# Performance work log

Hardware: AMD Instinct MI355X
Metric: run time of the kernel (lower is better)

## Reference

```python
import jax
import jax.numpy as jnp
from jax import lax

D_MODEL = 1024
BATCH = 4
SEQ = 8192
DEPTH = 2

CTX_LEN = 256
GRID_W = 64
N_BRANCH = 3
BRANCH_W = 512
MLA_HEADS = 8
MLA_NOPE = 64
MLA_ROPE = 32
MLA_QK = MLA_NOPE + MLA_ROPE
MLA_V = BRANCH_W // MLA_HEADS
MLA_Q_LORA = 256
MLA_KV_LORA = 128
GLA_HEADS = 4
GLA_DK = (D_MODEL // 2) // GLA_HEADS
GLA_DV = BRANCH_W // GLA_HEADS
GLA_GATE_RANK = 16
GLA_GATE_NORMALIZER = 16.0
RET_HEADS = 4
RET_DK = BRANCH_W // RET_HEADS
RET_DV = BRANCH_W // RET_HEADS
D_FF = 2816
CONV_W = 3
CHUNK = 64
Q_BLOCK = 128
ROPE_THETA = 10000.0
RET_THETA = 10000.0
EPS = 1e-6
F32 = jnp.float32

IN_LAYOUT = (
    ('mla_q', MLA_Q_LORA),
    ('mla_kv', MLA_KV_LORA),
    ('mla_kr', MLA_ROPE),
    ('gla_q', GLA_HEADS * GLA_DK),
    ('gla_k', GLA_HEADS * GLA_DK),
    ('gla_v', GLA_HEADS * GLA_DV),
    ('gla_g', GLA_HEADS * GLA_DV),
    ('gla_rf', GLA_GATE_RANK),
    ('gla_rb', GLA_GATE_RANK),
    ('ret_q', RET_HEADS * RET_DK),
    ('ret_k', RET_HEADS * RET_DK),
    ('ret_v', RET_HEADS * RET_DV),
    ('ret_g', RET_HEADS * RET_DV),
    ('gate_mla', D_MODEL),
    ('gate_gla', D_MODEL),
    ('gate_ret', D_MODEL),
)
N_IN = sum(width for _, width in IN_LAYOUT)
CTX_SIDE = ('mla_kv', 'mla_kr', 'gla_k', 'gla_v', 'gla_rf', 'gla_rb', 'ret_k', 'ret_v')
QUERY_SIDE = ('mla_q', 'gla_q', 'gla_g', 'ret_q', 'ret_g', 'gate_mla', 'gate_gla', 'gate_ret')


def rms_norm(x, w=None):
    x32 = x.astype(F32)
    y = x32 * lax.rsqrt(jnp.mean(x32 * x32, axis=-1, keepdims=True) + EPS)
    if w is not None:
        y = y * w.astype(F32)
    return y.astype(x.dtype)


def modulate(x, shift, scale):
    return x * (1 + scale) + shift


def split_heads(t, n_heads):
    b, s, _ = t.shape
    return t.reshape(b, s, n_heads, -1).transpose(0, 2, 1, 3)


def merge_heads(t):
    b, h, s, d = t.shape
    return t.transpose(0, 2, 1, 3).reshape(b, s, h * d)


def in_proj(a, w, names):
    out, start = {}, 0
    for name, width in IN_LAYOUT:
        if name in names:
            out[name] = a @ w[:, start:start + width]
        start += width
    return out


def rope_tables(pos, dim, theta):
    inv = theta ** (-jnp.arange(dim // 2, dtype=F32) * 2.0 / dim)
    ang = pos.astype(F32)[:, None] * inv[None, :]
    return jnp.cos(ang), jnp.sin(ang)


def retention_tables(pos):
    inv = 1.0 / (RET_THETA ** jnp.linspace(0.0, 1.0, RET_DK // 2, dtype=F32))
    ang = pos.astype(F32)[:, None] * inv[None, :]
    return jnp.cos(ang), jnp.sin(ang)


def rotate_half(x, cos, sin):
    n = x.shape[-1] // 2
    x1, x2 = x[..., :n], x[..., n:]
    return jnp.concatenate([x1 * cos - x2 * sin, x1 * sin + x2 * cos], axis=-1).astype(x.dtype)


def axial_rope(x, tabs):
    cos_r, sin_r, cos_c, sin_c = tabs
    half = x.shape[-1] // 2
    return jnp.concatenate([rotate_half(x[..., :half], cos_r, sin_r),
                            rotate_half(x[..., half:], cos_c, sin_c)], axis=-1)


def mla_rope(t, tabs):
    if tabs is None:
        return t
    return jnp.concatenate([t[..., :MLA_NOPE], axial_rope(t[..., MLA_NOPE:], tabs)], axis=-1)


def mla_queries(cq, q_norm_a, w_qb, q_norm, tabs):
    q = split_heads(rms_norm(cq, q_norm_a) @ w_qb, MLA_HEADS)
    return mla_rope(rms_norm(q, q_norm), tabs)


def mla_keys_values(ckv, kr, kv_norm_a, w_kvb, k_norm, tabs):
    kv = split_heads(rms_norm(ckv, kv_norm_a) @ w_kvb, MLA_HEADS)
    b, h, t, _ = kv.shape
    k_rope = jnp.broadcast_to(kr[:, None], (b, h, t, MLA_ROPE))
    k = rms_norm(jnp.concatenate([kv[..., :MLA_NOPE], k_rope], axis=-1), k_norm)
    return mla_rope(k, tabs), kv[..., MLA_NOPE:]


def attend(q, k, v):
    s = jnp.einsum('bhqd,bhkd->bhqk', q, k, preferred_element_type=F32) * (MLA_QK ** -0.5)
    p = jax.nn.softmax(s, axis=-1).astype(v.dtype)
    return jnp.einsum('bhqk,bhkd->bhqd', p, v)


def blocked_attend(q, k, v):
    b, h, s, d = q.shape
    qb = jnp.moveaxis(q.reshape(b, h, s // Q_BLOCK, Q_BLOCK, d), 2, 0)
    ob = lax.map(lambda qi: attend(qi, k, v), qb)
    return jnp.moveaxis(ob, 0, 2).reshape(b, h, s, v.shape[-1])


def chunk_mask(inclusive):
    idx = jnp.arange(CHUNK)
    return idx[:, None] >= idx[None, :] if inclusive else idx[:, None] > idx[None, :]


def gla_chunk_scan(q, k, v, log_a, s0, inclusive):
    b_, h, t, dk = k.shape
    dv = v.shape[-1]
    n = t // CHUNK
    kc = k.reshape(b_, h, n, CHUNK, dk).astype(F32)
    vc = v.reshape(b_, h, n, CHUNK, dv).astype(F32)
    cum = jnp.cumsum(log_a.reshape(b_, h, n, CHUNK, dk).astype(F32), axis=3)
    cum_last = cum[:, :, :, -1]
    inc = jnp.einsum('bhnjd,bhnjv->bhndv', kc * jnp.exp(cum_last[:, :, :, None] - cum), vc)

    def step(s, xs):
        decay, u = xs
        return decay[..., None] * s + u, s

    s_final, s_start = lax.scan(step, s0, (jnp.moveaxis(jnp.exp(cum_last), 2, 0), jnp.moveaxis(inc, 2, 0)))
    if q is None:
        return None, s_final
    s_start = jnp.moveaxis(s_start, 0, 2)
    q_dec = q.reshape(b_, h, n, CHUNK, dk).astype(F32) * jnp.exp(cum)
    att = jnp.einsum('bhnid,bhnjd->bhnij', q_dec, kc * jnp.exp(-cum))
    att = jnp.where(chunk_mask(inclusive), att, 0.0)
    o = jnp.einsum('bhnij,bhnjv->bhniv', att, vc) + jnp.einsum('bhnid,bhndv->bhniv', q_dec, s_start)
    return o.reshape(b_, h, t, dv).astype(v.dtype), s_final


def ret_chunk_scan(q, k, v, log_g, s0, inclusive):
    b_, h, t, dk = k.shape
    dv = v.shape[-1]
    n = t // CHUNK
    idx = jnp.arange(CHUNK, dtype=F32)
    lg = log_g.astype(F32)
    kc = k.reshape(b_, h, n, CHUNK, dk).astype(F32)
    vc = v.reshape(b_, h, n, CHUNK, dv).astype(F32)
    zeta = jnp.exp((CHUNK - 1 - idx)[None, :] * lg[:, None])
    inc = jnp.einsum('bhnjd,bhnjv->bhndv', kc * zeta[None, :, None, :, None], vc)
    g_chunk = jnp.exp(CHUNK * lg)[None, :, None, None]

    def step(s, u):
        return g_chunk * s + u, s

    s_final, s_start = lax.scan(step, s0, jnp.moveaxis(inc, 2, 0))
    if q is None:
        return None, s_final
    s_start = jnp.moveaxis(s_start, 0, 2)
    mask = chunk_mask(inclusive)
    rel = jnp.where(mask, idx[:, None] - idx[None, :], 0.0)
    dmat = jnp.where(mask[None], jnp.exp(rel[None] * lg[:, None, None]), 0.0)
    xi = jnp.exp((idx + 1.0)[None, :] * lg[:, None])
    qc = q.reshape(b_, h, n, CHUNK, dk).astype(F32)
    att = jnp.einsum('bhnid,bhnjd->bhnij', qc, kc) * dmat[None, :, None]
    o = (jnp.einsum('bhnij,bhnjv->bhniv', att, vc)
         + jnp.einsum('bhnid,bhndv->bhniv', qc, s_start) * xi[None, :, None, :, None])
    return o.reshape(b_, h, t, dv).astype(v.dtype), s_final


def scan_both_directions(chunk_fn, q, k, v, dec_f, dec_b, s_f, s_b, per_token_decay):
    rev = lambda t: None if t is None else jnp.flip(t, axis=2)
    o_f, s_f = chunk_fn(q, k, v, dec_f, s_f, True)
    o_b, s_b = chunk_fn(rev(q), rev(k), rev(v), rev(dec_b) if per_token_decay else dec_b, s_b, False)
    o = None if q is None else o_f + rev(o_b)
    return o, s_f, s_b


def gla_log_decay(r, w2, b):
    return jax.nn.log_sigmoid((r @ w2 + b).astype(F32)) / GLA_GATE_NORMALIZER


def gated_head_norm(o, g, w):
    return merge_heads(rms_norm(o, w)).astype(g.dtype) * jax.nn.silu(g)


def gated_merge(ys, gs, b_gate, w_branch, w_out):
    out = None
    for n in range(N_BRANCH):
        term = jax.nn.sigmoid(gs[n] + b_gate[n]) * (ys[n] @ w_branch[n])
        out = term if out is None else out + term
    return out @ w_out


def token_mixers(a, ac, need_ctx, lat_tabs, ret_lat_tabs, ret_ctx_tabs, w_in, b_gate,
                 mla_q_norm_a, mla_w_qb, mla_kv_norm_a, mla_w_kvb, mla_q_norm, mla_k_norm,
                 gla_w_gk2, gla_b_gk, gla_o_norm, ret_decay, w_branch, w_out):
    bsz = a.shape[0]
    p = in_proj(a, w_in, CTX_SIDE + QUERY_SIDE)
    pc = in_proj(ac, w_in, CTX_SIDE + QUERY_SIDE if need_ctx else CTX_SIDE)

    k_c, v_c = mla_keys_values(pc['mla_kv'], pc['mla_kr'], mla_kv_norm_a, mla_w_kvb, mla_k_norm, None)
    k_l, v_l = mla_keys_values(p['mla_kv'], p['mla_kr'], mla_kv_norm_a, mla_w_kvb, mla_k_norm, lat_tabs)
    q_l = mla_queries(p['mla_q'], mla_q_norm_a, mla_w_qb, mla_q_norm, lat_tabs)
    y_mla = merge_heads(blocked_attend(q_l, jnp.concatenate([k_c, k_l], axis=2),
                                       jnp.concatenate([v_c, v_l], axis=2)))

    def gla_inputs(z, with_q):
        q = split_heads(z['gla_q'], GLA_HEADS) * (GLA_DK ** -0.5) if with_q else None
        k = split_heads(z['gla_k'], GLA_HEADS)
        v = split_heads(z['gla_v'], GLA_HEADS)
        la_f = split_heads(gla_log_decay(z['gla_rf'], gla_w_gk2[0], gla_b_gk[0]), GLA_HEADS)
        la_b = split_heads(gla_log_decay(z['gla_rb'], gla_w_gk2[1], gla_b_gk[1]), GLA_HEADS)
        return q, k, v, la_f, la_b

    zg = jnp.zeros((bsz, GLA_HEADS, GLA_DK, GLA_DV), F32)
    o_gc, sg_f, sg_b = scan_both_directions(gla_chunk_scan, *gla_inputs(pc, need_ctx), zg, zg, True)
    o_gl, _, _ = scan_both_directions(gla_chunk_scan, *gla_inputs(p, True), sg_f, sg_b, True)
    y_gla = gated_head_norm(o_gl, p['gla_g'], gla_o_norm)

    log_g = -jnp.exp(ret_decay.astype(F32))

    def ret_inputs(z, tabs, with_q):
        q = rotate_half(split_heads(z['ret_q'], RET_HEADS), *tabs) if with_q else None
        k = rotate_half(split_heads(z['ret_k'], RET_HEADS), *tabs) * (RET_DK ** -0.5)
        v = split_heads(z['ret_v'], RET_HEADS)
        return q, k, v

    zr = jnp.zeros((bsz, RET_HEADS, RET_DK, RET_DV), F32)
    o_rc, sr_f, sr_b = scan_both_directions(ret_chunk_scan, *ret_inputs(pc, ret_ctx_tabs, need_ctx),
                                            log_g[0], log_g[1], zr, zr, False)
    o_rl, _, _ = scan_both_directions(ret_chunk_scan, *ret_inputs(p, ret_lat_tabs, True),
                                      log_g[0], log_g[1], sr_f, sr_b, False)
    y_ret = gated_head_norm(o_rl, p['ret_g'], None)

    y = gated_merge((y_mla, y_gla, y_ret), (p['gate_mla'], p['gate_gla'], p['gate_ret']),
                    b_gate, w_branch, w_out)
    if not need_ctx:
        return y, None
    q_c = mla_queries(pc['mla_q'], mla_q_norm_a, mla_w_qb, mla_q_norm, None)
    y_c = gated_merge((merge_heads(attend(q_c, k_c, v_c)),
                       gated_head_norm(o_gc, pc['gla_g'], gla_o_norm),
                       gated_head_norm(o_rc, pc['ret_g'], None)),
                      (pc['gate_mla'], pc['gate_gla'], pc['gate_ret']), b_gate, w_branch, w_out)
    return y, y_c

# ... rest of the reference not shown
```

## Files before the change

kernel.hip:

```cpp
#include <hip/hip_runtime.h>
#include <hip/hip_bf16.h>
#include <hip/hip_cooperative_groups.h>
#include <cstdio>
#include <cstdint>
namespace cg = cooperative_groups;
#define DI __device__ __forceinline__
#define LAS __attribute__((address_space(3)))
namespace pg8 {
#define PG8_LAS __attribute__((address_space(3)))
typedef unsigned short bf16_t;
typedef short bf16x8 __attribute__((ext_vector_type(8)));
typedef float f32x4 __attribute__((ext_vector_type(4)));
typedef unsigned u32x4 __attribute__((ext_vector_type(4)));
constexpr int BM = 256, BK = 64, HALF = 128, HTB = HALF * BK * 2  , STAGE_BYTES = 8 * HTB, NXCD = 8, WGM = 8;

__host__ __device__ __forceinline__ int lds_byte(int r, int c) { const int st = (r >> 4) * 2 + (c >> 5), rr = r & 15, cc = c & 31, ob = rr * 64 + cc * 2; return st * 1024 + (ob ^ (((ob >> 9) & 1) << 5)); }
__host__ __device__ __forceinline__ void stage_rc(int b, int& R, int& C) { const int st = b / 1024, sb = b % 1024, swz = sb ^ (((sb >> 9) & 1) << 5); R = (st >> 1) * 16 + swz / 64; C = (st & 1) * 32 + (swz % 64) / 2; }
__host__ __device__ __forceinline__ int perm32(int rho) { const int n = rho >> 4, i = rho & 15; return 8 * (i >> 2) + 4 * n + (i & 3); }

struct Unit { int pm, pn; };
struct Gemm { const bf16_t* A; const bf16_t* Bt; int M, N, K, lda; };

struct StaticOrder {
    int nM, nN, nwg, G, c;
// ... 151 lines not shown
constexpr size_t WS_ROPE = al256(WS_QKM + 256);
constexpr size_t WS_ROT = al256(WS_ROPE + (size_t)192 * 8 * 8);
constexpr size_t WS_HC  = al256(WS_ROT + (size_t)8448 * 64 * 8);
constexpr size_t WS_WT  = al256(WS_HC + (size_t)TC * DM * 4);
constexpr size_t WT_IN = 0, WT_QB = WT_IN + (size_t)7680 * 1024, WT_KVB = WT_QB + (size_t)768 * 256, WT_BR = WT_KVB + (size_t)1024 * 128,
                 WT_OUT = WT_BR + (size_t)3 * 1024 * 512, WT_MIX_END = WT_OUT + (size_t)1024 * 1024;
constexpr size_t WT_F1 = 0, WT_F2 = (size_t)5632 * 1024, WT_FFN_END = WT_F2 + (size_t)1024 * 2816;
constexpr size_t WT_ELEMS = WT_MIX_END > WT_FFN_END ? WT_MIX_END : WT_FFN_END;
constexpr size_t WS_A   = al256(WS_WT + WT_ELEMS * 2);
constexpr size_t WS_SM  = al256(WS_A + (size_t)TA * 1024 * 2);
constexpr size_t WS_Q   = al256(WS_SM + (size_t)TA * 512 * 2);
constexpr size_t WS_R4  = al256(WS_Q + (size_t)TA * 768 * 2);
constexpr size_t WS_OF  = al256(WS_R4 + (size_t)TA * 3072 * 2);
constexpr size_t WS_OB  = al256(WS_OF + (size_t)TA * 1024 * 2);
constexpr size_t WS_END_MIX = al256(WS_OB + (size_t)TA * 1024 * 2);
constexpr size_t WS_K   = WS_OF;
constexpr size_t WS_V   = WS_OB;
constexpr size_t WS_G   = WS_SM;
constexpr size_t WS_U   = al256(WS_G + (size_t)TA * DFF * 2);
constexpr size_t WS_END_FFN = al256(WS_U + (size_t)132 * 6 * DFF * 4);
constexpr size_t WS_NEED = WS_END_MIX > WS_END_FFN ? WS_END_MIX : WS_END_FFN;
static_assert((size_t)TA * 768 * 2 <= (size_t)TA * 1024 * 2, "K/V overlay must fit in OF/OB");

constexpr int LDS_BYTES = 150 * 1024;
constexpr int LDS_BARW = LDS_BYTES - 16;

struct Params { const float* in[26]; float* out; unsigned char* ws; int ph_lo, ph_hi; };
enum { I_X = 0, I_C, I_CTX, I_CCTX, I_WADA, I_BADA, I_N1W, I_N2W, I_WIN, I_BGATE, I_QNA, I_WQB, I_KVNA, I_WKVB, I_QN, I_KN, I_GK2, I_BGK, I_GON, I_RDEC, I_WBR, I_WOUT, I_WF1, I_WDW, I_BDW, I_WF2 };

DI float bflo(unsigned w) { return __uint_as_float(w << 16); }
DI float bfhi(unsigned w) { return __uint_as_float(w & 0xffff0000u); }
DI float bf2f(bf16_t x) { return __uint_as_float((unsigned)x << 16); }
DI unsigned pk2(float lo, float hi) { unsigned r; asm volatile("v_cvt_pk_bf16_f32 %0, %1, %2" : "=v"(r) : "v"(lo), "v"(hi)); return r; }
DI bf16_t f2bf(float x) { return (bf16_t)(pk2(x, 0.f) & 0xffffu); }
DI float wave_sum(float v) {
#pragma unroll
    for (int o = 1; o < 64; o <<= 1) v += __shfl_xor(v, o);
    return v;
}
DI float sigmoidf_(float x) { return 1.f / (1.f + __expf(-x)); }
DI void unpack8(u32x4 w, float* f) { f[0] = bflo(w.x); f[1] = bfhi(w.x); f[2] = bflo(w.y); f[3] = bfhi(w.y); f[4] = bflo(w.z); f[5] = bfhi(w.z); f[6] = bflo(w.w); f[7] = bfhi(w.w); }
DI u32x4 pack8(const float* f) { u32x4 w; w.x = pk2(f[0], f[1]); w.y = pk2(f[2], f[3]); w.z = pk2(f[4], f[5]); w.w = pk2(f[6], f[7]); return w; }

DI void rowinfo(int m, int& b, int& pos, int& isctx) {
    if (m < TL) { b = m >> 13; pos = m & 8191; isctx = 0; } else { const int j = m - TL; b = j >> 8; pos = j & 255; isctx = 1; }
}

DI void phase_prologue(const Params& P, LAS unsigned char* lds) {
    const int tid = threadIdx.x, wave = tid >> 6, lane = tid & 63;
    LAS float* cond = (LAS float*)lds;
    LAS float* part = cond + 5 * 1024;
    const float* c = P.in[I_C]; const float* cc = P.in[I_CCTX];
    for (int i = tid; i < 5 * 1024; i += NTHREADS) { const int r = i >> 10, k = i & 1023; const float v = r < 4 ? c[r * 1024 + k] : cc[k]; cond[i] = v / (1.f + expf(-v)); }
    __syncthreads();
    float* MOD = (float*)(P.ws + WS_MOD);
// ... 253 lines not shown
        }
    }
    DI void operator()(const pg8::f32x4 (&acc)[2][2][4][2], const pg8::Unit& u, int wr, int wc, int fr, int fq) const {
#pragma unroll
        for (int ai = 0; ai < 2; ++ai)
#pragma unroll
            for (int m = 0; m < 4; ++m) { const int row = u.pm * 256 + ai * 128 + wr * 64 + m * 16 + fr;
#pragma unroll
                for (int bj = 0; bj < 2; ++bj) { const int col = u.pn * 256 + bj * 128 + wc * 32 + 8 * fq;
                    emit(row, col, acc[ai][bj][m][0], acc[ai][bj][m][1]); } }
    }
};

DI float dpp_ror1(float x) { return __int_as_float(__builtin_amdgcn_update_dpp(0, __float_as_int(x), 0x121, 0xf, 0xf, false)); }
DI float dpp_ror15(float x) { return __int_as_float(__builtin_amdgcn_update_dpp(0, __float_as_int(x), 0x12F, 0xf, 0xf, false)); }
DI float gelu_gate(float x, float u) { const float t2 = 1.5957691216057308f * (x + 0.044715f * x * x * x); return x / (1.f + __expf(-t2)) * u; }
struct EpiFfnConv {
    static constexpr bool PERM = true, AFTER_DRAIN = false;
    bf16_t* ACT; float* HALO; const float* wdw; const float* bdw; LAS float* X;
    DI void operator()(const pg8::f32x4 (&acc)[2][2][4][2], const pg8::Unit& u, int wr, int wc, int fr, int fq) const {
        const int ch = 128 * u.pn + 32 * wc + 8 * fq, xc = 32 * wc + 8 * fq;
        float w0[8], w1[8], w2[8], bb[8];
#pragma unroll
        for (int k = 0; k < 8; ++k) { w0[k] = wdw[ch + k]; w1[k] = wdw[DFF + ch + k]; w2[k] = wdw[2 * DFF + ch + k]; bb[k] = bdw[ch + k]; }
#pragma unroll
        for (int ai = 0; ai < 2; ++ai) {
            if (fr == 0) {
#pragma unroll
                for (int k = 0; k < 8; ++k) X[((ai * 2 + wr) * 2 + 0) * 128 + xc + k] = acc[ai][0][0][k >> 2][k & 3]; }
            if (fr == 15) {
#pragma unroll
// ... 25 lines not shown
                    const float gp = fr > 0 ? pa : pb, gn = fr < 15 ? na : nb;
                    const float x = w0[k] * gp + w1[k] * g + w2[k] * gn + bb[k];
                    xs[k] = x; o[k] = gelu_gate(x, up);
                }
                *(u32x4*)(ACT + (size_t)row * DFF + ch) = pack8(o);
                if (ai == 0 && m == 0 && wr == 0 && fr == 0 && !first_tile_row_is_seq_start) { float* h = HALO + ((size_t)u.pm * 6 + 0) * DFF + ch;
#pragma unroll
                    for (int k = 0; k < 8; ++k) { h[k] = acc[0][0][0][k >> 2][k & 3]; h[DFF + k] = xs[k]; h[2 * DFF + k] = acc[0][1][0][k >> 2][k & 3]; } }
                if (ai == 1 && m == 3 && wr == 1 && fr == 15 && !last_tile_row_is_seq_end) { float* h = HALO + ((size_t)u.pm * 6 + 3) * DFF + ch;
#pragma unroll
                    for (int k = 0; k < 8; ++k) { h[k] = acc[1][0][3][k >> 2][k & 3]; h[DFF + k] = xs[k]; h[2 * DFF + k] = acc[1][1][3][k >> 2][k & 3]; } }
            }
        }
    }
};
DI void phase_convfix(const Params& P, int l) {
    bf16_t* ACT = (bf16_t*)(P.ws + WS_G); const float* HALO = (const float*)(P.ws + WS_U);
    const float* wdw = P.in[I_WDW] + (size_t)l * 3 * DFF; const float* bdw = P.in[I_BDW] + (size_t)l * DFF; (void)bdw;
    const int total = 127 * DFF;
    for (int i = blockIdx.x * NTHREADS + threadIdx.x; i < total; i += gridDim.x * NTHREADS) {
        const int pm = i / DFF, c = i - pm * DFF;
        if ((pm & 31) == 31) continue;
        const float* hl = HALO + ((size_t)pm * 6 + 3) * DFF + c; const float* hf = HALO + ((size_t)(pm + 1) * 6 + 0) * DFF + c;
        const float g_last = hl[0], x_last = hl[DFF], u_last = hl[2 * DFF], g_first = hf[0], x_first = hf[DFF], u_first = hf[2 * DFF];
        ACT[(size_t)(pm * 256 + 255) * DFF + c] = f2bf(gelu_gate(x_last + wdw[2 * DFF + c] * g_first, u_last));
        ACT[(size_t)(pm * 256 + 256) * DFF + c] = f2bf(gelu_gate(x_first + wdw[c] * g_last, u_first));
    }
}
template <int MODE>
DI void run_gemm(LAS unsigned char* lds, const bf16_t* A, int lda, const bf16_t* Bt, int M, int N, int K, const Epi<MODE>& E) {
    int Kop = K; if (K < 512) asm volatile("" : "+s"(Kop));
    pg8::Gemm g{A, Bt, M, N, Kop, lda}; pg8::StaticOrder S; S.init(M, N, (int)gridDim.x, (int)blockIdx.x);
    pg8::gemm_phase<Epi<MODE>, pg8::StaticOrder, true, true>((PG8_LAS unsigned char*)lds, g, S, E);
}
DI void run_gemm_ffnconv(LAS unsigned char* lds, const bf16_t* A, const bf16_t* Bt, int M, const EpiFfnConv& E) {
    pg8::Gemm g{A, Bt, M, 5632, 1024, 1024}; pg8::StaticOrder S; S.init(M, 5632, (int)gridDim.x, (int)blockIdx.x);
    pg8::gemm_phase<EpiFfnConv, pg8::StaticOrder, true, true>((PG8_LAS unsigned char*)lds, g, S, E);
}

DI void phase_qkpost(const Params& P, int l, LAS unsigned* lmax, const bool probe = false) {
    const int tid = threadIdx.x, wave = tid >> 6, lane = tid & 63, gw = blockIdx.x * NWAVES + wave, ngw = gridDim.x * NWAVES;
    const bf16_t* __restrict__ SM = (const bf16_t*)(P.ws + WS_SM); bf16_t* __restrict__ Q = (bf16_t*)(P.ws + WS_Q); bf16_t* __restrict__ K = (bf16_t*)(P.ws + WS_K); bf16_t* __restrict__ V = (bf16_t*)(P.ws + WS_V);
// ... 308 lines not shown
constexpr int END = CSUM + 1024;
static_assert(END <= LDS_BYTES - 16, "scan LDS");
constexpr size_t US_OFF = 0, DL_OFF = (size_t)64 * 3 * 16384 * 2;
static_assert(DL_OFF + (size_t)64 * 3 * 128 * 4 <= (size_t)3584 * 1024 * 2, "scan hand-off must fit in the dead part of the weight region");
DI int crow(int r, int hi) { return (r & 3) + 8 * (r >> 2) + 4 * hi; }
#define SC_BAR() do { asm volatile("s_waitcnt lgkmcnt(0)" ::: "memory"); __builtin_amdgcn_s_barrier(); asm volatile("" ::: "memory"); } while (0)
#define SMFMA(a, b, c) __builtin_amdgcn_mfma_f32_32x32x16_bf16((a), (b), (c), 0, 0, 0)
}
DI void phase_scan(const Params& P, int l, char* lds, const int pass) {
    using namespace scn;
    const int tid = threadIdx.x, wid = tid >> 6, lane = tid & 63, r32 = lane & 31, hi = lane >> 5;
    const bf16_t* R4 = (const bf16_t*)(P.ws + WS_R4); const bf16_t* SM = (const bf16_t*)(P.ws + WS_SM);
    bf16_t* UST = (bf16_t*)(P.ws + WS_WT + US_OFF); float* DLG = (float*)(P.ws + WS_WT + DL_OFF);
    const int nitems = pass == 1 ? 192 : 256;
    for (int item = blockIdx.x; item < nitems; item += gridDim.x) {
        int seg, scan; if (pass == 1) { seg = item % 3; scan = item / 3; } else { seg = item & 3; scan = item >> 2; }
        const int dir = scan & 1, hd = (scan >> 1) & 7, b = scan >> 4;
        const bool gla = hd < 4; const int hh = hd & 3;
        const int qcol = gla ? hh * 128 : 1536 + hh * 128, kcol = gla ? 512 + hh * 128 : 2048 + hh * 128, vcol = (gla ? 1024 : 2560) + hh * 128;
        bf16_t* Od = (bf16_t*)(P.ws + (dir ? WS_OB : WS_OF)); const int ocol = hd * 128;
        const int pti = wid >> 2, pdj = wid & 3, pd = 32 * pdj + r32;
        const int vt = wid >> 1, dt0 = 2 * (wid & 1);
        bf16x8 w2h = {0, 0, 0, 0, 0, 0, 0, 0}, w2l = {0, 0, 0, 0, 0, 0, 0, 0}; float bias = 0.f, lg = 0.f;
        if (gla) { const float* W2 = P.in[I_GK2] + (size_t)(l * 2 + dir) * 16 * 512 + hh * 128 + pd;
#pragma unroll
            for (int j = 0; j < 8; ++j) { const float w = W2[(8 * hi + j) * 512]; const unsigned u = __float_as_uint(w) & 0xffff0000u; const float res = w - __uint_as_float(u);
                w2h[j] = (short)(u >> 16); w2l[j] = (short)(__float_as_uint(res) >> 16); }
            bias = P.in[I_BGK][(l * 2 + dir) * 512 + hh * 128 + pd]; }
        else lg = -expf(P.in[I_RDEC][(l * 2 + dir) * 4 + hh]);
        f32x16 S0 = {}, S1 = {}; float clsum = 0.f;
        __syncthreads();
        if (pass == 2) {
            for (int sp = 0; sp < seg; ++sp) {
                const bf16_t* U = UST + (size_t)(scan * 3 + sp) * 16384; const float* DL = DLG + (size_t)(scan * 3 + sp) * 128;
                const float e0 = __expf(DL[32 * dt0 + r32]), e1 = __expf(DL[32 * (dt0 + 1) + r32]);
#pragma unroll
                for (int r = 0; r < 16; ++r) { const int v = 32 * vt + crow(r, hi);
                    S0[r] = S0[r] * e0 + bf2f(U[v * 128 + 32 * dt0 + r32]); S1[r] = S1[r] * e1 + bf2f(U[v * 128 + 32 * (dt0 + 1) + r32]); }
            }
#pragma unroll
            for (int r = 0; r < 16; ++r) { const int v = 32 * vt + crow(r, hi);
                *(bf16_t*)(lds + ST + v * 272 + (32 * dt0 + r32) * 2) = f2bf(S0[r]); *(bf16_t*)(lds + ST + v * 272 + (32 * (dt0 + 1) + r32) * 2) = f2bf(S1[r]); }
            { const int i = tid >> 4, j = 32 + (tid & 15) * 2; *(unsigned*)(lds + PM + i * 144 + j * 2) = 0u; }
        }
        u32x4 pq0 = {0u, 0u, 0u, 0u}, pq1 = pq0, pk0, pk1, pr = pq0, pv0, pv1;
#define ROWBASE(n) (dir == 0 ? ((n) < 4 ? TL + b * CTX + 64 * (n) : b * SEQ + 64 * ((n) - 4)) : ((n) < 4 ? TL + b * CTX + 64 * (3 - (n)) : b * SEQ + 64 * (127 - ((n) - 4))))
#define SC_LOADQK(n) do { const int rb_ = ROWBASE(n); \
        if (pass == 2) { pq0 = *(const u32x4*)(R4 + (size_t)(rb_ + (tid >> 4)) * 3072 + qcol + 8 * (tid & 15)); pq1 = *(const u32x4*)(R4 + (size_t)(rb_ + 32 + (tid >> 4)) * 3072 + qcol + 8 * (tid & 15)); } \
        pk0 = *(const u32x4*)(R4 + (size_t)(rb_ + (tid >> 4)) * 3072 + kcol + 8 * (tid & 15)); pk1 = *(const u32x4*)(R4 + (size_t)(rb_ + 32 + (tid >> 4)) * 3072 + kcol + 8 * (tid & 15)); \
        if (tid < 128) pr = *(const u32x4*)(SM + (size_t)(rb_ + (tid >> 1)) * 512 + 416 + dir * 16 + 8 * (tid & 1)); } while (0)
#define SC_LOADV(n) do { const int rb_ = ROWBASE(n); \
        pv0 = *(const u32x4*)(R4 + (size_t)(rb_ + lane) * 3072 + vcol + 8 * wid); pv1 = *(const u32x4*)(R4 + (size_t)(rb_ + lane) * 3072 + vcol + 64 + 8 * wid); } while (0)
#define SC_STOREQK() do { if (pass == 2) { *(u32x4*)(lds + RQ + sr0 * 256 + (tid & 15) * 16) = pq0; *(u32x4*)(lds + RQ + sr1 * 256 + (tid & 15) * 16) = pq1; } \
        *(u32x4*)(lds + RK + sr0 * 256 + (tid & 15) * 16) = pk0; *(u32x4*)(lds + RK + sr1 * 256 + (tid & 15) * 16) = pk1; \
        if (tid < 128) *(u32x4*)(lds + RR + srr * 32 + (tid & 1) * 16) = pr; } while (0)
        const int sr0 = dir ? 63 - (tid >> 4) : (tid >> 4), sr1 = dir ? 31 - (tid >> 4) : 32 + (tid >> 4);
        const int srr = dir ? 63 - (tid >> 1) : (tid >> 1), svi = dir ? 63 - lane : lane;
        const int n0 = 33 * seg;
        SC_LOADQK(n0); SC_STOREQK(); SC_LOADQK(n0 + 1); SC_LOADV(n0);
        for (int n = n0; n < n0 + 33; ++n) {
            int r32v = r32, hiv = hi; asm volatile("" : "+v"(r32v), "+v"(hiv));
            SC_BAR();
            { char* vb = lds + VT + (8 * wid) * 144 + svi * 2;
              const unsigned w0[4] = {pv0.x, pv0.y, pv0.z, pv0.w}, w1[4] = {pv1.x, pv1.y, pv1.z, pv1.w};
#pragma unroll
              for (int e = 0; e < 4; ++e) { *(bf16_t*)(vb + (2 * e) * 144) = (bf16_t)(w0[e] & 0xffffu); *(bf16_t*)(vb + (2 * e + 1) * 144) = (bf16_t)(w0[e] >> 16);
                  *(bf16_t*)(vb + (64 + 2 * e) * 144) = (bf16_t)(w1[e] & 0xffffu); *(bf16_t*)(vb + (64 + 2 * e + 1) * 144) = (bf16_t)(w1[e] >> 16); }
              if (n + 1 < n0 + 33) SC_LOADV(n + 1); }
            {
                f32x16 cum; float cl;
                if (gla) {
                    f32x16 la;
                    { const bf16x8 a0 = *(const bf16x8*)(lds + RR + (32 * pti + r32v) * 32 + hiv * 16);
                      la = SMFMA(a0, w2h, (f32x16{})); la = SMFMA(a0, w2l, la); }
                    float ssum = 0.f;
#pragma unroll
                    for (int r = 0; r < 16; ++r) { const float x0 = la[r] + bias;
                        la[r] = (fminf(x0, 0.f) - __logf(1.f + __expf(-fabsf(x0)))) * (1.f / 16.f);
                        ssum += la[r]; }
                    const float cs_own = ssum + __shfl_xor(ssum, 32);
                    if (hiv == 0) *(float*)(lds + CSUM + (pti * 128 + pd) * 4) = cs_own;
                    SC_BAR();
                    const float cs_other = *(const float*)(lds + CSUM + ((1 - pti) * 128 + pd) * 4);
// ... 32 lines not shown
                            *(bf16_t*)(qdb + cr * 272) = f2bf(q * e1);
                            *(bf16_t*)(knb + cr * 272) = f2bf(kn);
                            *(bf16_t*)(keb + cr * 2) = f2bf(kn * ecl);
                            if ((r & 3) == 3) { asm volatile("" ::: "memory"); } }
                    } else {
#pragma unroll
                        for (int r = 0; r < 16; ++r) { const int cr = (r & 3) + 8 * (r >> 2);
                            const float k = bf2f(*(const bf16_t*)(rkb + cr * 256));
                            *(bf16_t*)(keb + cr * 2) = f2bf(k * __expf(cl - cum[r]));
                            if ((r & 3) == 3) { asm volatile("" ::: "memory"); } }
                    }
                    if (pti == 0 && hiv == 0) *(float*)(lds + DEC + pd * 4) = ecl;
                }
            }
            SC_BAR();
            if (n + 1 < n0 + 33) { SC_STOREQK(); if (n + 2 < n0 + 33) SC_LOADQK(n + 2); }
            f32x16 oacc = {};
            if (pass == 2) {
                if (wid < 3) {
                    const int ti = (wid + 1) >> 1, tj = wid >> 1; f32x16 T0 = {};
#pragma unroll
                    for (int kk = 0; kk < 8; ++kk) { const bf16x8 a = *(const bf16x8*)(lds + QD + (32 * ti + r32v) * 272 + (16 * kk + 8 * hiv) * 2), bb = *(const bf16x8*)(lds + KN + (32 * tj + r32v) * 272 + (16 * kk + 8 * hiv) * 2);
                        T0 = SMFMA(a, bb, T0); }
#pragma unroll
                    for (int r = 0; r < 16; ++r) { const int cr = (r & 3) + 8 * (r >> 2); const int ib = 32 * ti + 4 * hiv, j = 32 * tj + r32v; int jm = j - (dir ? 0 : 1) - ib; asm volatile("" : "+v"(jm));
                        *(bf16_t*)(lds + PM + ib * 144 + j * 2 + cr * 144) = f2bf(cr > jm ? T0[r] : 0.f); }
                }
                { const int ti = wid >> 2, vj = wid & 3;
#pragma unroll
                  for (int kk = 0; kk < 8; ++kk) { const bf16x8 a = *(const bf16x8*)(lds + QD + (32 * ti + r32v) * 272 + (16 * kk + 8 * hiv) * 2), bb = *(const bf16x8*)(lds + ST + (32 * vj + r32v) * 272 + (16 * kk + 8 * hiv) * 2);
                      oacc = SMFMA(a, bb, oacc); } }
// ... 11 lines not shown
                SC_BAR();
                { const int ti = wid >> 2, vj = wid & 3;
#pragma unroll
                  for (int kk = 0; kk < 4; ++kk) { const bf16x8 a = *(const bf16x8*)(lds + PM + (32 * ti + r32v) * 144 + (16 * kk + 8 * hiv) * 2), bb = *(const bf16x8*)(lds + VT + (32 * vj + r32v) * 144 + (16 * kk + 8 * hiv) * 2);
                      oacc = SMFMA(a, bb, oacc); }
                  const int rb = ROWBASE(n);
#pragma unroll
                  for (int r = 0; r < 16; ++r) { const int i = 32 * ti + crow(r, hiv), row = rb + (dir ? 63 - i : i);
                      Od[(size_t)row * 1024 + ocol + 32 * vj + r32v] = f2bf(oacc[r]); } }
#pragma unroll
                for (int r = 0; r < 16; ++r) { const int cr = (r & 3) + 8 * (r >> 2); char* stb = lds + ST + (32 * vt + 4 * hiv) * 272 + (32 * dt0 + r32v) * 2;
                    *(bf16_t*)(stb + cr * 272) = f2bf(S0[r]); *(bf16_t*)(stb + cr * 272 + 64) = f2bf(S1[r]); }
            }
        }
        if (pass == 1) {
            bf16_t* U = UST + (size_t)(scan * 3 + seg) * 16384;
#pragma unroll
            for (int r = 0; r < 16; ++r) { const int v = 32 * vt + crow(r, hi);
                U[v * 128 + 32 * dt0 + r32] = f2bf(S0[r]); U[v * 128 + 32 * (dt0 + 1) + r32] = f2bf(S1[r]); }
            if (pti == 0 && hi == 0) DLG[(size_t)(scan * 3 + seg) * 128 + pd] = clsum;
        }
#undef ROWBASE
#undef SC_LOADQK
#undef SC_LOADV
#undef SC_STOREQK
    }
    __syncthreads();
}

constexpr int PH_PER_LAYER = 15, N_PHASES = 1 + 2 * PH_PER_LAYER;
#ifndef PHEN
#define PHEN(q) 1
#endif
#ifdef PROBE_GEMM
#define REPG for (int rep_ = 0; rep_ < 2; ++rep_)
#else
#define REPG
#endif
#ifdef PROBE_EW
#define REPE for (int rep_ = 0; rep_ < 2; ++rep_)
#else
#define REPE
#endif
#define PH(k) if (lo <= (k) && (k) < hi && ((k) == lo || (xcd_barrier(xbar), true)))
template <int l>
DI void layer_program(const Params& P, int lo, int hi, LAS unsigned char* lds, unsigned char* lds_raw, const XcdBarrier& xbar) {
    constexpr int base = 1 + PH_PER_LAYER * l;
    constexpr int Mlat = (l == 0) ? TA : TL;
#define WSP(T, off) ((T*)(P.ws + (off)))
#define MODL (WSP(const float, WS_MOD) + (size_t)l * 5 * 6144)
#define HIN_L ((l == 0) ? P.in[I_X] : (const float*)P.out)
#define HIN_C ((l == 0) ? P.in[I_CTX] : WSP(const float, WS_HC))
    PH(base + 0) if (PHEN(0)) REPE { if (blockIdx.x == 0 && threadIdx.x < 64) WSP(unsigned, WS_QKM)[threadIdx.x] = 0u;
        phase_norm(HIN_L, HIN_C, P.in[I_N1W] + l * DM, MODL, 0, 1, WSP(bf16_t, WS_A), TA); if (l > 0) phase_wconv_mixer(P, l, lds); }
    PH(base + 1) if (PHEN(1)) REPG { Epi<EM_PLAIN> E{}; E.O0 = WSP(bf16_t, WS_SM); E.ld0 = 512; run_gemm<EM_PLAIN>(lds, WSP(bf16_t, WS_A), 1024, WSP(bf16_t, WS_WT) + WT_IN, TA, 512, 1024, E); }
    PH(base + 2) if (PHEN(2)) REPG { { Epi<EM_PLAIN> E{}; E.O0 = WSP(bf16_t, WS_Q); E.ld0 = 768; run_gemm<EM_PLAIN>(lds, WSP(bf16_t, WS_SM), 512, WSP(bf16_t, WS_WT) + WT_QB, TA, 768, 256, E); }
                  { Epi<EM_KV> E2{}; E2.O0 = WSP(bf16_t, WS_K); E2.O1 = WSP(bf16_t, WS_V); run_gemm<EM_KV>(lds, WSP(bf16_t, WS_SM) + 256, 512, WSP(bf16_t, WS_WT) + WT_KVB, TA, 1024, 128, E2); } }
    PH(base + 3) if (PHEN(3)) {
#ifdef PROBE_EW
        phase_qkpost(P, l, (LAS unsigned*)lds, true);
#endif
        phase_qkpost(P, l, (LAS unsigned*)lds); }
    PH(base + 4) if (PHEN(4)) {
#ifdef PROBE_ATTN
        phase_attention(P, l, (char*)lds_raw, WSP(bf16_t, WS_OF), 1024);
#endif
        phase_attention(P, l, (char*)lds_raw, WSP(bf16_t, WS_Q), 768);
        { Epi<EM_BIG> E{}; E.O0 = WSP(bf16_t, WS_R4); E.fa = WSP(const float, WS_ROT); run_gemm<EM_BIG>(lds, WSP(bf16_t, WS_A), 1024, WSP(bf16_t, WS_WT) + WT_IN + (size_t)512 * 1024, TA, 3072, 1024, E); } }
    PH(base + 5) if (PHEN(6)) phase_scan(P, l, (char*)lds_raw, 1);
    PH(base + 6) if (PHEN(6)) phase_scan(P, l, (char*)lds_raw, 2);
    PH(base + 7) if (PHEN(7)) {
#ifdef PROBE_EW
        phase_scanpost(P, l, Mlat, true);
#endif
        phase_scanpost(P, l, Mlat); }
    PH(base + 8) if (PHEN(8)) { Epi<EM_GATES> E{}; E.O0 = WSP(bf16_t, WS_R4); E.O1 = WSP(bf16_t, WS_OF); E.fa = P.in[I_BGATE] + (size_t)l * 3072; run_gemm<EM_GATES>(lds, WSP(bf16_t, WS_A), 1024, WSP(bf16_t, WS_WT) + WT_IN + (size_t)3584 * 1024, Mlat, 4096, 1024, E); }
    PH(base + 9) if (PHEN(9)) REPG {
        { Epi<EM_BRANCH> E{}; E.O0 = WSP(bf16_t, WS_OB); E.Gsrc = WSP(bf16_t, WS_R4); E.ipar = 0; run_gemm<EM_BRANCH>(lds, WSP(bf16_t, WS_Q), 768, WSP(bf16_t, WS_WT) + WT_BR, Mlat, 1024, 512, E); }
        { Epi<EM_BRANCH> E{}; E.O0 = WSP(bf16_t, WS_OB); E.Gsrc = WSP(bf16_t, WS_R4) + 1024; E.ipar = 1; run_gemm<EM_BRANCH>(lds, WSP(bf16_t, WS_OF), 1024, WSP(bf16_t, WS_WT) + WT_BR + (size_t)1024 * 512, Mlat, 1024, 512, E); }
        { Epi<EM_BRANCH> E{}; E.O0 = WSP(bf16_t, WS_OB); E.Gsrc = WSP(bf16_t, WS_R4) + 2048; E.ipar = 2; run_gemm<EM_BRANCH>(lds, WSP(bf16_t, WS_OF) + 512, 1024, WSP(bf16_t, WS_WT) + WT_BR + (size_t)2048 * 512, Mlat, 1024, 512, E); } }
    PH(base + 10) if (PHEN(10)) { Epi<EM_RES> E{}; E.fa = MODL; E.ipar = 2; E.hin_l = HIN_L; E.hin_c = HIN_C; E.hout_l = P.out; E.hout_c = WSP(float, WS_HC);
                   run_gemm<EM_RES>(lds, WSP(bf16_t, WS_OB), 1024, WSP(bf16_t, WS_WT) + WT_OUT, Mlat, 1024, 1024, E); }
    PH(base + 11) if (PHEN(11)) REPE { phase_norm(P.out, WSP(const float, WS_HC), P.in[I_N2W] + l * DM, MODL, 3, 4, WSP(bf16_t, WS_A), Mlat); phase_wconv_ffn(P, l, lds); }
    PH(base + 12) if (PHEN(12)) { EpiFfnConv E{}; E.ACT = WSP(bf16_t, WS_G); E.HALO = WSP(float, WS_U); E.wdw = P.in[I_WDW] + (size_t)l * 3 * DFF; E.bdw = P.in[I_BDW] + (size_t)l * DFF; E.X = (LAS float*)(lds + 131072);
                   run_gemm_ffnconv(lds, WSP(bf16_t, WS_A), WSP(bf16_t, WS_WT) + WT_F1, Mlat, E); }
    PH(base + 13) if (PHEN(13)) REPE phase_convfix(P, l);
    PH(base + 14) if (PHEN(14)) { Epi<EM_RES> E{}; E.fa = MODL; E.ipar = 5; E.hin_l = P.out; E.hin_c = WSP(const float, WS_HC); E.hout_l = P.out; E.hout_c = WSP(float, WS_HC);
                   run_gemm<EM_RES>(lds, WSP(bf16_t, WS_G), DFF, WSP(bf16_t, WS_WT) + WT_F2, Mlat, 1024, DFF, E); }
}
__global__ void __launch_bounds__(NTHREADS, 2) fwd_kernel(Params P) {
    extern __shared__ __attribute__((aligned(16))) unsigned char lds_raw[];
    LAS unsigned char* lds = (LAS unsigned char*)lds_raw;
    cg::grid_group grid = cg::this_grid();
    const int lo = P.ph_lo, hi = P.ph_hi;
    Params* G = (Params*)(P.ws + WS_PAR + (size_t)blockIdx.x * 256);
    if (threadIdx.x == 0) {
#pragma unroll
        for (int i = 0; i < 26; ++i) G->in[i] = P.in[i];
        G->out = P.out; G->ws = P.ws; G->ph_lo = lo; G->ph_hi = hi;
    }
    __syncthreads();
    asm volatile("" ::: "memory");
// ... 45 lines not shown
```

Baseline: 6.208 ms.

## Merge input projections, reorder scans before attention, rebalance scan segments, fuse convfix

Folds the two input-projection GEMMs into one EM_INPROJ GEMM over 3584 columns. Moves the GLA/retention scan passes ahead of the MLA up-projection and attention, and relocates the K/V buffers into the R4 region so they do not collide. The scan work is rebalanced, with GLA split into 4/5 segments and retention into 2/3 segments of uneven length. The convolution-boundary fix is done per owned tile at the start of the FFN-out GEMM phase, which removes one grid-wide phase barrier. Sigmoid and GELU now use raw exp2/rcp intrinsics. pk2 gains an s_nop, which looks like a hazard workaround and adds a small cost.

```diff
diff --git a/kernel.hip b/kernel.hip
--- a/kernel.hip
+++ b/kernel.hip
@@ -189,13 +189,13 @@
 constexpr size_t WS_OF  = al256(WS_R4 + (size_t)TA * 3072 * 2);
 constexpr size_t WS_OB  = al256(WS_OF + (size_t)TA * 1024 * 2);
 constexpr size_t WS_END_MIX = al256(WS_OB + (size_t)TA * 1024 * 2);
-constexpr size_t WS_K   = WS_OF;
-constexpr size_t WS_V   = WS_OB;
+constexpr size_t WS_K   = WS_R4;
+constexpr size_t WS_V   = al256(WS_K + (size_t)TA * 768 * 2);
 constexpr size_t WS_G   = WS_SM;
 constexpr size_t WS_U   = al256(WS_G + (size_t)TA * DFF * 2);
 constexpr size_t WS_END_FFN = al256(WS_U + (size_t)132 * 6 * DFF * 4);
 constexpr size_t WS_NEED = WS_END_MIX > WS_END_FFN ? WS_END_MIX : WS_END_FFN;
-static_assert((size_t)TA * 768 * 2 <= (size_t)TA * 1024 * 2, "K/V overlay must fit in OF/OB");
+static_assert(WS_V + (size_t)TA * 512 * 2 <= WS_OF, "K/V overlay must fit in R4");
 
 constexpr int LDS_BYTES = 150 * 1024;
 constexpr int LDS_BARW = LDS_BYTES - 16;
@@ -206,14 +206,14 @@
 DI float bflo(unsigned w) { return __uint_as_float(w << 16); }
 DI float bfhi(unsigned w) { return __uint_as_float(w & 0xffff0000u); }
 DI float bf2f(bf16_t x) { return __uint_as_float((unsigned)x << 16); }
-DI unsigned pk2(float lo, float hi) { unsigned r; asm volatile("v_cvt_pk_bf16_f32 %0, %1, %2" : "=v"(r) : "v"(lo), "v"(hi)); return r; }
+DI unsigned pk2(float lo, float hi) { unsigned r; asm volatile("s_nop 0\n\tv_cvt_pk_bf16_f32 %0, %1, %2" : "=v"(r) : "v"(lo), "v"(hi)); return r; }
 DI bf16_t f2bf(float x) { return (bf16_t)(pk2(x, 0.f) & 0xffffu); }
 DI float wave_sum(float v) {
 #pragma unroll
     for (int o = 1; o < 64; o <<= 1) v += __shfl_xor(v, o);
     return v;
 }
-DI float sigmoidf_(float x) { return 1.f / (1.f + __expf(-x)); }
+DI float sigmoidf_(float x) { return __builtin_amdgcn_rcpf(1.f + __builtin_amdgcn_exp2f(-1.4426950408889634f * x)); }
 DI void unpack8(u32x4 w, float* f) { f[0] = bflo(w.x); f[1] = bfhi(w.x); f[2] = bflo(w.y); f[3] = bfhi(w.y); f[4] = bflo(w.z); f[5] = bfhi(w.z); f[6] = bflo(w.w); f[7] = bfhi(w.w); }
 DI u32x4 pack8(const float* f) { u32x4 w; w.x = pk2(f[0], f[1]); w.y = pk2(f[2], f[3]); w.z = pk2(f[4], f[5]); w.w = pk2(f[6], f[7]); return w; }
 
@@ -497,7 +497,7 @@
 
 DI float dpp_ror1(float x) { return __int_as_float(__builtin_amdgcn_update_dpp(0, __float_as_int(x), 0x121, 0xf, 0xf, false)); }
 DI float dpp_ror15(float x) { return __int_as_float(__builtin_amdgcn_update_dpp(0, __float_as_int(x), 0x12F, 0xf, 0xf, false)); }
-DI float gelu_gate(float x, float u) { const float t2 = 1.5957691216057308f * (x + 0.044715f * x * x * x); return x / (1.f + __expf(-t2)) * u; }
+DI float gelu_gate(float x, float u) { const float t2 = (-1.5957691216057308f * 1.4426950408889634f) * (x + 0.044715f * x * x * x); return x * __builtin_amdgcn_rcpf(1.f + __builtin_amdgcn_exp2f(t2)) * u; }
 struct EpiFfnConv {
     static constexpr bool PERM = true, AFTER_DRAIN = false;
     bf16_t* ACT; float* HALO; const float* wdw; const float* bdw; LAS float* X;
@@ -553,18 +553,29 @@
         }
     }
 };
-DI void phase_convfix(const Params& P, int l) {
+DI void convfix_tile(const Params& P, int l, int pm) {
+    if (pm >= TL / 256) return;
     bf16_t* ACT = (bf16_t*)(P.ws + WS_G); const float* HALO = (const float*)(P.ws + WS_U);
-    const float* wdw = P.in[I_WDW] + (size_t)l * 3 * DFF; const float* bdw = P.in[I_BDW] + (size_t)l * DFF; (void)bdw;
-    const int total = 127 * DFF;
-    for (int i = blockIdx.x * NTHREADS + threadIdx.x; i < total; i += gridDim.x * NTHREADS) {
-        const int pm = i / DFF, c = i - pm * DFF;
-        if ((pm & 31) == 31) continue;
-        const float* hl = HALO + ((size_t)pm * 6 + 3) * DFF + c; const float* hf = HALO + ((size_t)(pm + 1) * 6 + 0) * DFF + c;
-        const float g_last = hl[0], x_last = hl[DFF], u_last = hl[2 * DFF], g_first = hf[0], x_first = hf[DFF], u_first = hf[2 * DFF];
-        ACT[(size_t)(pm * 256 + 255) * DFF + c] = f2bf(gelu_gate(x_last + wdw[2 * DFF + c] * g_first, u_last));
-        ACT[(size_t)(pm * 256 + 256) * DFF + c] = f2bf(gelu_gate(x_first + wdw[c] * g_last, u_first));
-    }
+    const float* wdw = P.in[I_WDW] + (size_t)l * 3 * DFF;
+    for (int c = threadIdx.x; c < 2 * DFF; c += NTHREADS) {
+        const int which = c >= DFF, ch = which ? c - DFF : c;
+        if (which == 0) {
+            if ((pm & 31) == 0) continue;
+            const float* hf = HALO + ((size_t)pm * 6 + 0) * DFF + ch; const float g_prev = HALO[((size_t)(pm - 1) * 6 + 3) * DFF + ch];
+            ACT[(size_t)(pm * 256) * DFF + ch] = f2bf(gelu_gate(hf[DFF] + wdw[ch] * g_prev, hf[2 * DFF]));
+        } else {
+            if ((pm & 31) == 31) continue;
+            const float* hl = HALO + ((size_t)pm * 6 + 3) * DFF + ch; const float g_next = HALO[((size_t)(pm + 1) * 6 + 0) * DFF + ch];
+            ACT[(size_t)(pm * 256 + 255) * DFF + ch] = f2bf(gelu_gate(hl[DFF] + wdw[2 * DFF + ch] * g_next, hl[2 * DFF]));
+        }
+    }
+}
+DI void phase_convfix_mine(const Params& P, int l, int M) {
+    pg8::StaticOrder S; S.init(M, 1024, (int)gridDim.x, (int)blockIdx.x);
+    pg8::Unit u; int prev = -1;
+    for (int i = 0; S.next(i, u); ++i) { if (u.pm != prev) convfix_tile(P, l, u.pm); prev = u.pm; }
+    asm volatile("s_waitcnt vmcnt(0)" ::: "memory");
+    __syncthreads();
 }
 template <int MODE>
 DI void run_gemm(LAS unsigned char* lds, const bf16_t* A, int lda, const bf16_t* Bt, int M, int N, int K, const Epi<MODE>& E) {
@@ -903,9 +914,12 @@
     bf16_t* UST = (bf16_t*)(P.ws + WS_WT + US_OFF); float* DLG = (float*)(P.ws + WS_WT + DL_OFF);
     const int nitems = pass == 1 ? 192 : 256;
     for (int item = blockIdx.x; item < nitems; item += gridDim.x) {
-        int seg, scan; if (pass == 1) { seg = item % 3; scan = item / 3; } else { seg = item & 3; scan = item >> 2; }
-        const int dir = scan & 1, hd = (scan >> 1) & 7, b = scan >> 4;
-        const bool gla = hd < 4; const int hh = hd & 3;
+        bool gla; int seg, g;
+        if (pass == 1) { gla = item < 128; if (gla) { seg = item & 3; g = item >> 2; } else { seg = (item - 128) & 1; g = (item - 128) >> 1; } }
+        else { gla = item < 160; if (gla) { seg = item % 5; g = item / 5; } else { seg = (item - 160) % 3; g = (item - 160) / 3; } }
+        const int dir = g & 1, hh = (g >> 1) & 3, b = g >> 3, hd = hh + (gla ? 0 : 4);
+        const int uidx0 = gla ? g * 4 : 128 + g * 2;
+        const int n0 = gla ? seg * 26 + (seg < 2 ? seg : 2) : 44 * seg, nlen = gla ? (seg < 2 ? 27 : 26) : 44;
         const int qcol = gla ? hh * 128 : 1536 + hh * 128, kcol = gla ? 512 + hh * 128 : 2048 + hh * 128, vcol = (gla ? 1024 : 2560) + hh * 128;
         bf16_t* Od = (bf16_t*)(P.ws + (dir ? WS_OB : WS_OF)); const int ocol = hd * 128;
         const int pti = wid >> 2, pdj = wid & 3, pd = 32 * pdj + r32;
@@ -921,7 +935,7 @@
         __syncthreads();
         if (pass == 2) {
             for (int sp = 0; sp < seg; ++sp) {
-                const bf16_t* U = UST + (size_t)(scan * 3 + sp) * 16384; const float* DL = DLG + (size_t)(scan * 3 + sp) * 128;
+                const bf16_t* U = UST + (size_t)(uidx0 + sp) * 16384; const float* DL = DLG + (size_t)(uidx0 + sp) * 128;
                 const float e0 = __expf(DL[32 * dt0 + r32]), e1 = __expf(DL[32 * (dt0 + 1) + r32]);
 #pragma unroll
                 for (int r = 0; r < 16; ++r) { const int v = 32 * vt + crow(r, hi);
@@ -945,9 +959,8 @@
         if (tid < 128) *(u32x4*)(lds + RR + srr * 32 + (tid & 1) * 16) = pr; } while (0)
         const int sr0 = dir ? 63 - (tid >> 4) : (tid >> 4), sr1 = dir ? 31 - (tid >> 4) : 32 + (tid >> 4);
         const int srr = dir ? 63 - (tid >> 1) : (tid >> 1), svi = dir ? 63 - lane : lane;
-        const int n0 = 33 * seg;
         SC_LOADQK(n0); SC_STOREQK(); SC_LOADQK(n0 + 1); SC_LOADV(n0);
-        for (int n = n0; n < n0 + 33; ++n) {
+        for (int n = n0; n < n0 + nlen; ++n) {
             int r32v = r32, hiv = hi; asm volatile("" : "+v"(r32v), "+v"(hiv));
             SC_BAR();
             { char* vb = lds + VT + (8 * wid) * 144 + svi * 2;
@@ -955,7 +968,7 @@
 #pragma unroll
               for (int e = 0; e < 4; ++e) { *(bf16_t*)(vb + (2 * e) * 144) = (bf16_t)(w0[e] & 0xffffu); *(bf16_t*)(vb + (2 * e + 1) * 144) = (bf16_t)(w0[e] >> 16);
                   *(bf16_t*)(vb + (64 + 2 * e) * 144) = (bf16_t)(w1[e] & 0xffffu); *(bf16_t*)(vb + (64 + 2 * e + 1) * 144) = (bf16_t)(w1[e] >> 16); }
-              if (n + 1 < n0 + 33) SC_LOADV(n + 1); }
+              if (n + 1 < n0 + nlen) SC_LOADV(n + 1); }
             {
                 f32x16 cum; float cl;
                 if (gla) {
@@ -1018,7 +1031,7 @@
                 }
             }
             SC_BAR();
-            if (n + 1 < n0 + 33) { SC_STOREQK(); if (n + 2 < n0 + 33) SC_LOADQK(n + 2); }
+            if (n + 1 < n0 + nlen) { SC_STOREQK(); if (n + 2 < n0 + nlen) SC_LOADQK(n + 2); }
             f32x16 oacc = {};
             if (pass == 2) {
                 if (wid < 3) {
@@ -1060,11 +1073,11 @@
             }
         }
         if (pass == 1) {
-            bf16_t* U = UST + (size_t)(scan * 3 + seg) * 16384;
+            bf16_t* U = UST + (size_t)(uidx0 + seg) * 16384;
 #pragma unroll
             for (int r = 0; r < 16; ++r) { const int v = 32 * vt + crow(r, hi);
                 U[v * 128 + 32 * dt0 + r32] = f2bf(S0[r]); U[v * 128 + 32 * (dt0 + 1) + r32] = f2bf(S1[r]); }
-            if (pti == 0 && hi == 0) DLG[(size_t)(scan * 3 + seg) * 128 + pd] = clsum;
+            if (pti == 0 && hi == 0) DLG[(size_t)(uidx0 + seg) * 128 + pd] = clsum;
         }
 #undef ROWBASE
 #undef SC_LOADQK
@@ -1074,7 +1087,7 @@
     __syncthreads();
 }
 
-constexpr int PH_PER_LAYER = 15, N_PHASES = 1 + 2 * PH_PER_LAYER;
+constexpr int PH_PER_LAYER = 14, N_PHASES = 1 + 2 * PH_PER_LAYER;
 #ifndef PHEN
 #define PHEN(q) 1
 #endif
@@ -1099,22 +1112,17 @@
 #define HIN_C ((l == 0) ? P.in[I_CTX] : WSP(const float, WS_HC))
     PH(base + 0) if (PHEN(0)) REPE { if (blockIdx.x == 0 && threadIdx.x < 64) WSP(unsigned, WS_QKM)[threadIdx.x] = 0u;
         phase_norm(HIN_L, HIN_C, P.in[I_N1W] + l * DM, MODL, 0, 1, WSP(bf16_t, WS_A), TA); if (l > 0) phase_wconv_mixer(P, l, lds); }
-    PH(base + 1) if (PHEN(1)) REPG { Epi<EM_PLAIN> E{}; E.O0 = WSP(bf16_t, WS_SM); E.ld0 = 512; run_gemm<EM_PLAIN>(lds, WSP(bf16_t, WS_A), 1024, WSP(bf16_t, WS_WT) + WT_IN, TA, 512, 1024, E); }
-    PH(base + 2) if (PHEN(2)) REPG { { Epi<EM_PLAIN> E{}; E.O0 = WSP(bf16_t, WS_Q); E.ld0 = 768; run_gemm<EM_PLAIN>(lds, WSP(bf16_t, WS_SM), 512, WSP(bf16_t, WS_WT) + WT_QB, TA, 768, 256, E); }
+    PH(base + 1) if (PHEN(1)) { Epi<EM_INPROJ> E{}; E.O0 = WSP(bf16_t, WS_R4); E.O1 = WSP(bf16_t, WS_SM); E.fa = WSP(const float, WS_ROT); run_gemm<EM_INPROJ>(lds, WSP(bf16_t, WS_A), 1024, WSP(bf16_t, WS_WT) + WT_IN, TA, 3584, 1024, E); }
+    PH(base + 2) if (PHEN(6)) phase_scan(P, l, (char*)lds_raw, 1);
+    PH(base + 3) if (PHEN(6)) phase_scan(P, l, (char*)lds_raw, 2);
+    PH(base + 4) if (PHEN(2)) REPG { { Epi<EM_PLAIN> E{}; E.O0 = WSP(bf16_t, WS_Q); E.ld0 = 768; run_gemm<EM_PLAIN>(lds, WSP(bf16_t, WS_SM), 512, WSP(bf16_t, WS_WT) + WT_QB, TA, 768, 256, E); }
                   { Epi<EM_KV> E2{}; E2.O0 = WSP(bf16_t, WS_K); E2.O1 = WSP(bf16_t, WS_V); run_gemm<EM_KV>(lds, WSP(bf16_t, WS_SM) + 256, 512, WSP(bf16_t, WS_WT) + WT_KVB, TA, 1024, 128, E2); } }
-    PH(base + 3) if (PHEN(3)) {
+    PH(base + 5) if (PHEN(3)) {
 #ifdef PROBE_EW
         phase_qkpost(P, l, (LAS unsigned*)lds, true);
 #endif
         phase_qkpost(P, l, (LAS unsigned*)lds); }
-    PH(base + 4) if (PHEN(4)) {
-#ifdef PROBE_ATTN
-        phase_attention(P, l, (char*)lds_raw, WSP(bf16_t, WS_OF), 1024);
-#endif
-        phase_attention(P, l, (char*)lds_raw, WSP(bf16_t, WS_Q), 768);
-        { Epi<EM_BIG> E{}; E.O0 = WSP(bf16_t, WS_R4); E.fa = WSP(const float, WS_ROT); run_gemm<EM_BIG>(lds, WSP(bf16_t, WS_A), 1024, WSP(bf16_t, WS_WT) + WT_IN + (size_t)512 * 1024, TA, 3072, 1024, E); } }
-    PH(base + 5) if (PHEN(6)) phase_scan(P, l, (char*)lds_raw, 1);
-    PH(base + 6) if (PHEN(6)) phase_scan(P, l, (char*)lds_raw, 2);
+    PH(base + 6) if (PHEN(4)) phase_attention(P, l, (char*)lds_raw, WSP(bf16_t, WS_Q), 768);
     PH(base + 7) if (PHEN(7)) {
 #ifdef PROBE_EW
         phase_scanpost(P, l, Mlat, true);
@@ -1130,8 +1138,7 @@
     PH(base + 11) if (PHEN(11)) REPE { phase_norm(P.out, WSP(const float, WS_HC), P.in[I_N2W] + l * DM, MODL, 3, 4, WSP(bf16_t, WS_A), Mlat); phase_wconv_ffn(P, l, lds); }
     PH(base + 12) if (PHEN(12)) { EpiFfnConv E{}; E.ACT = WSP(bf16_t, WS_G); E.HALO = WSP(float, WS_U); E.wdw = P.in[I_WDW] + (size_t)l * 3 * DFF; E.bdw = P.in[I_BDW] + (size_t)l * DFF; E.X = (LAS float*)(lds + 131072);
                    run_gemm_ffnconv(lds, WSP(bf16_t, WS_A), WSP(bf16_t, WS_WT) + WT_F1, Mlat, E); }
-    PH(base + 13) if (PHEN(13)) REPE phase_convfix(P, l);
-    PH(base + 14) if (PHEN(14)) { Epi<EM_RES> E{}; E.fa = MODL; E.ipar = 5; E.hin_l = P.out; E.hin_c = WSP(const float, WS_HC); E.hout_l = P.out; E.hout_c = WSP(float, WS_HC);
+    PH(base + 13) if (PHEN(14)) { phase_convfix_mine(P, l, Mlat); Epi<EM_RES> E{}; E.fa = MODL; E.ipar = 5; E.hin_l = P.out; E.hin_c = WSP(const float, WS_HC); E.hout_l = P.out; E.hout_c = WSP(float, WS_HC);
                    run_gemm<EM_RES>(lds, WSP(bf16_t, WS_G), DFF, WSP(bf16_t, WS_WT) + WT_F2, Mlat, 1024, DFF, E); }
 }
 __global__ void __launch_bounds__(NTHREADS, 2) fwd_kernel(Params P) {
```

Measured after the change: 6.101 ms. No clear change (-1.7%).
